# Kernel optimization log

Hardware: AMD Instinct MI355X
Metric: run time of the kernel (lower is better)

## Reference

```python
import jax, jax.numpy as jnp
from jax import lax

D_MODEL = 1024
BATCH = 8
SEQ = 4096
DEPTH = 2
DEC_BATCH = 32
DEC_SEQ = 32
PAST_LEN = 2048

CHUNK = 64
N_META = 16
Q_BLOCK = 128
N_MIXERS = 2
N_FOX = (DEPTH + 1) // 2
N_MLSTM = DEPTH // 2
FOX_HEADS = 16
FOX_HEAD_DIM = D_MODEL // FOX_HEADS
MLSTM_HEADS = 4
MLSTM_DV = D_MODEL // MLSTM_HEADS
MLSTM_DK = MLSTM_DV // 2
D_FF = 4 * D_MODEL
EPS = 1e-6
NEG = -1e30
FOX_IN = 3 * D_MODEL + FOX_HEADS
FOX_SPLITS = [D_MODEL, 2 * D_MODEL, 3 * D_MODEL]
_HK = MLSTM_HEADS * MLSTM_DK
_HV = MLSTM_HEADS * MLSTM_DV
MLSTM_IN = 2 * _HK + 2 * _HV + 2 * MLSTM_HEADS
MLSTM_SPLITS = [_HK, 2 * _HK, 2 * _HK + _HV, 2 * _HK + 2 * _HV, 2 * _HK + 2 * _HV + MLSTM_HEADS]
MLSTM_PAD = (-N_META) % CHUNK


def rmsnorm(x, g):
    xf = x.astype(jnp.float32)
    y = xf * lax.rsqrt(jnp.mean(xf * xf, axis=-1, keepdims=True) + EPS)
    return (y * g.astype(jnp.float32)).astype(x.dtype)


def sq_relu_mlp(h, w_up, w_down):
    u = jnp.einsum('btd,df->btf', h, w_up)
    return jnp.einsum('btf,fd->btd', jnp.square(jax.nn.relu(u)), w_down)


def fox_attend(q, k, v, Fq, Fk, q_offset):
    B, Tq, H, dh = q.shape
    Tk = k.shape[1]
    blk = min(Q_BLOCK, Tq)
    nb = -(-Tq // blk)
    pad = nb * blk - Tq
    qp = jnp.pad(q, ((0, 0), (0, pad), (0, 0), (0, 0)))
    Fqp = jnp.pad(Fq, ((0, 0), (0, pad), (0, 0)))
    q_blocks = qp.reshape(B, nb, blk, H, dh).transpose(1, 0, 2, 3, 4)
    F_blocks = Fqp.reshape(B, nb, blk, H).transpose(1, 0, 3, 2)
    starts = q_offset + jnp.arange(nb) * blk
    Fk_t = Fk.transpose(0, 2, 1)
    kpos = jnp.arange(Tk)
    scale = FOX_HEAD_DIM ** -0.5

    def one_block(args):
        qb, Fb, s0 = args
        qpos = s0 + jnp.arange(blk)
        logits = jnp.einsum('bqhd,bkhd->bhqk', qb, k, preferred_element_type=jnp.float32) * scale
        logits = logits + Fb[..., :, None] - Fk_t[..., None, :]
        logits = jnp.where(kpos[None, None, None, :] <= qpos[None, None, :, None], logits, -jnp.inf)
        p = jax.nn.softmax(logits, axis=-1)
        return jnp.einsum('bhqk,bkhd->bqhd', p.astype(v.dtype), v)

    out = lax.map(one_block, (q_blocks, F_blocks, starts))
    return out.transpose(1, 0, 2, 3, 4).reshape(B, nb * blk, H, dh)[:, :Tq]


def fox_mixer(h, w_in, b_f, g_q, g_k, w_out, past):
    B, T, _ = h.shape
    proj = jnp.einsum('btd,de->bte', h, w_in)
    q, k, v, f = jnp.split(proj, FOX_SPLITS, axis=-1)
    shp = (B, T, FOX_HEADS, FOX_HEAD_DIM)
    q = rmsnorm(q.reshape(shp), g_q)
    k = rmsnorm(k.reshape(shp), g_k)
    v = v.reshape(shp)
    logf = jax.nn.log_sigmoid((f + b_f).astype(jnp.float32))
    if past is None:
        k_all, v_all, logf_all, offset = k, v, logf, 0
    else:
        k_past, v_past, logf_past = past
        offset = k_past.shape[1]
        k_all = jnp.concatenate([k_past.astype(k.dtype), k], axis=1)
        v_all = jnp.concatenate([v_past.astype(v.dtype), v], axis=1)
        logf_all = jnp.concatenate([logf_past.astype(jnp.float32), logf], axis=1)
    F = jnp.cumsum(logf_all, axis=1)
    o = fox_attend(q, k_all, v_all, F[:, offset:], F, offset)
    y = jnp.einsum('bte,ed->btd', o.reshape(B, T, D_MODEL), w_out)
    return y, (k, v, logf)


def mlstm_chunkwise(q, k, v, i_pre, logf, C0, n0, m0, block):
    B, L, H, _ = q.shape
    nb = L // block

    def to_blocks(a):
        a = a.reshape((B, nb, block) + a.shape[2:])
        return jnp.moveaxis(a, (1, 3), (0, 2))

    tri = jnp.tril(jnp.ones((block, block), dtype=bool))

    def step(carry, xs):
        C, n, m = carry
        qb, kb, vb, ib, fb = xs
        b = jnp.cumsum(fb, axis=-1)
        Dm = jnp.where(tri, b[..., :, None] - b[..., None, :] + ib[..., None, :], -jnp.inf)
        inter = b + m[..., None]
        mt = jnp.maximum(inter, jnp.max(Dm, axis=-1))
        w_inter = jnp.exp(inter - mt)
        S = jnp.einsum('bhtk,bhsk->bhts', qb, kb) * jnp.exp(Dm - mt[..., None])
        num = w_inter[..., None] * jnp.einsum('bhtk,bhvk->bhtv', qb, C) + jnp.einsum('bhts,bhsv->bhtv', S, vb)
        den = w_inter * jnp.einsum('bhtk,bhk->bht', qb, n) + jnp.sum(S, axis=-1)
        h = num / jnp.maximum(jnp.abs(den), jnp.exp(-mt))[..., None]
        m_new = mt[..., -1]
        g = b[..., -1:] - b + ib
        decay = jnp.exp(b[..., -1] + m - m_new)
        wg = jnp.exp(g - m_new[..., None])
        C_new = decay[..., None, None] * C + jnp.einsum('bhs,bhsv,bhsk->bhvk', wg, vb, kb)
        n_new = decay[..., None] * n + jnp.einsum('bhs,bhsk->bhk', wg, kb)
        return (C_new, n_new, m_new), h

    xs = (to_blocks(q), to_blocks(k), to_blocks(v), to_blocks(i_pre), to_blocks(logf))
    (C, n, m), hs = lax.scan(step, (C0, n0, m0), xs)
    h = jnp.moveaxis(hs, (0, 2), (1, 3)).reshape(B, L, H, hs.shape[-1])
    return h, C, n, m


def mlstm_mixer(h, w_in, b_i, b_f, g_h, w_out, C0, n0, m0, block, pad_front):
    B, T, _ = h.shape
    H, DK, DV = MLSTM_HEADS, MLSTM_DK, MLSTM_DV
    proj = jnp.einsum('btd,de->bte', h, w_in).astype(jnp.float32)
    q, k, v, o, ig, fg = jnp.split(proj, MLSTM_SPLITS, axis=-1)
    q = q.reshape(B, T, H, DK)
    k = k.reshape(B, T, H, DK) * (DK ** -0.5)
    v = v.reshape(B, T, H, DV)
    i_pre = ig + b_i.astype(jnp.float32)
    logf = jax.nn.log_sigmoid(fg + b_f.astype(jnp.float32))
    if pad_front:
        p4 = ((0, 0), (pad_front, 0), (0, 0), (0, 0))
        p3 = ((0, 0), (pad_front, 0), (0, 0))
        q, k, v = jnp.pad(q, p4), jnp.pad(k, p4), jnp.pad(v, p4)
        i_pre = jnp.pad(i_pre, p3, constant_values=NEG)
        logf = jnp.pad(logf, p3)
    hh, C, n, m = mlstm_chunkwise(q, k, v, i_pre, logf, C0.astype(jnp.float32),
                                  n0.astype(jnp.float32), m0.astype(jnp.float32), block)
    hh = rmsnorm(hh[:, pad_front:], g_h)
    o = jax.nn.sigmoid(o.reshape(B, T, H, DV))
    y = jnp.einsum('bte,ed->btd', (hh * o).reshape(B, T, H * DV).astype(h.dtype), w_out)
    return y, (C, n, m)


def run_trunk(x, fox_past, mlstm_init, mlstm_block, mlstm_pad,
              g_mix, g_ffn, fox_w_in, fox_b_f, fox_g_q, fox_g_k, fox_w_out,
              mlstm_w_in, mlstm_b_i, mlstm_b_f, mlstm_g_h, mlstm_w_out,
              ffn_w_up, ffn_w_down, g_final):
    fox_new, mlstm_new = [], []
    for i in range(DEPTH):
        h = rmsnorm(x, g_mix[i])
        j = i // N_MIXERS
        if i % N_MIXERS == 0:
            past = None if fox_past is None else (fox_past[0][j], fox_past[1][j], fox_past[2][j])
            y, st = fox_mixer(h, fox_w_in[j], fox_b_f[j], fox_g_q[j], fox_g_k[j], fox_w_out[j], past)
            fox_new.append(st)
        else:
            y, st = mlstm_mixer(h, mlstm_w_in[j], mlstm_b_i[j], mlstm_b_f[j], mlstm_g_h[j], mlstm_w_out[j],
                                mlstm_init[0][j], mlstm_init[1][j], mlstm_init[2][j], mlstm_block, mlstm_pad)
            mlstm_new.append(st)
        x = x + y
        x = x + sq_relu_mlp(rmsnorm(x, g_ffn[i]), ffn_w_up[i], ffn_w_down[i])
    out = rmsnorm(x, g_final)
    fk = jnp.stack([s[0] for s in fox_new])
    fv = jnp.stack([s[1] for s in fox_new])
    fl = jnp.stack([s[2] for s in fox_new])
    mC = jnp.stack([s[0] for s in mlstm_new])
    mn = jnp.stack([s[1] for s in mlstm_new])
    mm = jnp.stack([s[2] for s in mlstm_new])
    return out, fk, fv, fl, mC, mn, mm


def setup_inputs(seed: int = 0) -> dict:
    key = jax.random.key(seed)
    ks = jax.random.split(key, 26)
    f32 = jnp.float32

    def nrm(k, shape, scale):
        return jax.random.normal(k, shape, f32) * scale

    H, dh = FOX_HEADS, FOX_HEAD_DIM
    MH, DK, DV = MLSTM_HEADS, MLSTM_DK, MLSTM_DV
    return {
        'x_prompt': nrm(ks[0], (BATCH, SEQ, D_MODEL), 1.0),
        'x_sample': nrm(ks[1], (DEC_BATCH, DEC_SEQ, D_MODEL), 1.0),
        'cache_fox_k': nrm(ks[2], (N_FOX, DEC_BATCH, PAST_LEN, H, dh), 1.0),
        'cache_fox_v': nrm(ks[3], (N_FOX, DEC_BATCH, PAST_LEN, H, dh), 1.0),
        'cache_fox_logf': jax.nn.log_sigmoid(3.0 + nrm(ks[4], (N_FOX, DEC_BATCH, PAST_LEN, H), 1.0)),
        'state_mlstm_C': nrm(ks[5], (N_MLSTM, DEC_BATCH, MH, DV, DK), 0.1),
        'state_mlstm_n': nrm(ks[6], (N_MLSTM, DEC_BATCH, MH, DK), 0.1),
        'state_mlstm_m': nrm(ks[7], (N_MLSTM, DEC_BATCH, MH), 1.0),
        'meta_tokens': nrm(ks[8], (N_META, D_MODEL), 1.0),
        'g_mix': 1.0 + nrm(ks[9], (DEPTH, D_MODEL), 0.02),
        'g_ffn': 1.0 + nrm(ks[10], (DEPTH, D_MODEL), 0.02),
        'fox_w_in': nrm(ks[11], (N_FOX, D_MODEL, FOX_IN), D_MODEL ** -0.5),
        'fox_b_f': 3.0 + nrm(ks[12], (N_FOX, H), 0.1),
        'fox_g_q': 1.0 + nrm(ks[13], (N_FOX, dh), 0.02),
        'fox_g_k': 1.0 + nrm(ks[14], (N_FOX, dh), 0.02),
        'fox_w_out': nrm(ks[15], (N_FOX, D_MODEL, D_MODEL), D_MODEL ** -0.5),
        'mlstm_w_in': nrm(ks[16], (N_MLSTM, D_MODEL, MLSTM_IN), D_MODEL ** -0.5),
        'mlstm_b_i': nrm(ks[17], (N_MLSTM, MH), 0.1),
        'mlstm_b_f': 3.0 + nrm(ks[18], (N_MLSTM, MH), 0.1),
        'mlstm_g_h': 1.0 + nrm(ks[19], (N_MLSTM, MH, DV), 0.02),
        'mlstm_w_out': nrm(ks[20], (N_MLSTM, MH * DV, D_MODEL), (MH * DV) ** -0.5),
        'ffn_w_up': nrm(ks[21], (DEPTH, D_MODEL, D_FF), D_MODEL ** -0.5),
        'ffn_w_down': nrm(ks[22], (DEPTH, D_FF, D_MODEL), D_FF ** -0.5),
        'g_final': 1.0 + nrm(ks[23], (D_MODEL,), 0.02),
    }

# ... rest of the reference not shown
```

## Files before the change

kernel.hip:

```cpp
#include <hip/hip_runtime.h>
#include <hip/hip_cooperative_groups.h>
#include <cstdio>
#include <cstdint>
namespace cg = cooperative_groups;

constexpr int DM = 1024, TP = 4112, NB = 8, SEQL = 4096, NMETA = 16, DB = 32, DT = 32, PAST = 2048, DFF = 4096;
constexpr int MP = NB * TP;
constexpr int MTOT = MP + DB * DT;
constexpr int MPAD = 34048;
constexpr int NIN = 3328;
constexpr int PPAD = 240;
constexpr int PLEN = 4352;
constexpr int GSLEN = 2112;
constexpr float EPSN = 1e-6f;
constexpr float LOG2E = 1.4426950408889634f;
constexpr float QSCALE = 0.125f * LOG2E;

constexpr int NWAVES = 8, NTHR = 512;
constexpr int LDS_BYTES = 147456;
constexpr size_t MiB = 1u << 20;
constexpr size_t WS_CTL = 0;
constexpr size_t WS_WFIN = 1 * MiB, WS_WFOUT = 8 * MiB, WS_WMIN = 10 * MiB, WS_WMOUT = 17 * MiB, WS_WUP0 = 19 * MiB, WS_WUP1 = 27 * MiB, WS_WDN0 = 35 * MiB, WS_WDN1 = 43 * MiB;
constexpr size_t WS_SSQ = 51 * MiB, WS_G = 54 * MiB, WS_GS = 57 * MiB, WS_GI = 62 * MiB, WS_GF = 63 * MiB, WS_HSSQ = 64 * MiB;
constexpr size_t WS_X = 74 * MiB, WS_XB = 207 * MiB;
// ... 314 lines not shown
#pragma unroll
                for (int m = 0; m < 4; ++m)
#pragma unroll
                    for (int n = 0; n < 2; ++n) acc[a][b][m][n] = (f32x4){0.f, 0.f, 0.f, 0.f};
        cur = nxt; cA = nA; cB = nB; ++ui;
        if constexpr (ALIGN_EPI) { if (wr == 1) PG8_BAR; }
    }
    PG8_WAIT_V(0);
    if constexpr (!ALIGN_EPI) { if (wr == 0) PG8_BAR; }
    PG8_BAR;
    if constexpr (Epi::AFTER_DRAIN) { E.fused(acc, cur, wr, wc, fr, fq, lds, wid, lane); S.done(cur); }
#undef PG8_SA
#undef PG8_SB
#undef PG8_STAGE
#undef PG8_LDA
#undef PG8_LDB
#undef PG8_MMA
#undef PG8_WAIT_V
#undef PG8_WAIT_L
#undef PG8_BAR
#undef PG8_SCHED
}
}

#ifndef PG8_SP2
#define PG8_SP2 true
#endif
#ifndef PG8_ALIGN
#define PG8_ALIGN true
#endif

#define LAS __attribute__((address_space(3)))
typedef unsigned short bf16;
typedef unsigned u32x4 __attribute__((ext_vector_type(4)));
typedef unsigned u32x2 __attribute__((ext_vector_type(2)));
typedef float f32x4 __attribute__((ext_vector_type(4)));
typedef float f32x16 __attribute__((ext_vector_type(16)));
typedef short bf16x8 __attribute__((ext_vector_type(8)));
typedef short v4i16_t __attribute__((ext_vector_type(4)));
typedef LAS unsigned char* lptr;
typedef const LAS unsigned char* clptr;

__device__ __forceinline__ unsigned f2bf(float f) { unsigned u = __builtin_bit_cast(unsigned, f); return (u + 0x7fffu + ((u >> 16) & 1u)) >> 16; }
__device__ __forceinline__ unsigned pk2(float lo, float hi) { return pg8::cvt_pk_bf16(lo, hi); }
__device__ __forceinline__ float bf2f(unsigned short b) { return __builtin_bit_cast(float, (unsigned)b << 16); }
__device__ __forceinline__ float wave_sum(float v) {
#pragma unroll
    for (int o = 1; o < 64; o <<= 1) v += __shfl_xor(v, o);
    return v;
}
#define LDS_WAIT() asm volatile("s_waitcnt lgkmcnt(0)" ::: "memory")
#define LDS_BARRIER() asm volatile("s_waitcnt lgkmcnt(0)\n\ts_barrier" ::: "memory")

__device__ __forceinline__ void p0_transpose_item(const float* W, int K, int N, bf16* WT, const float* g, bool foxperm, LAS float* scr, int item, int nblk, int lane) {
    const int kb = item / nblk, nb = item % nblk, k0 = 64 * kb, n0 = 32 * nb;
#pragma unroll 8
    for (int i = 0; i < 32; ++i) { const int kk = 2 * i + (lane >> 5); const int n = n0 + (lane & 31); float v = n < N ? W[(size_t)(k0 + kk) * N + n] : 0.f; if (g) v *= g[k0 + kk]; scr[kk * 33 + (lane & 31)] = v; }
    LDS_WAIT(); asm volatile("" ::: "memory");
    const int c = lane & 7;
    int prow0 = n0;
    if (foxperm) { const int l = n0 & 255; prow0 = (n0 & ~255) + 128 * ((l >> 5) & 1) + 32 * ((l >> 6) & 3); }
#pragma unroll
    for (int j = 0; j < 4; ++j) { const int n = (lane >> 3) + 8 * j; const LAS float* s = scr + (8 * c) * 33 + n;
        u32x4 o; o.x = pk2(s[0 * 33], s[1 * 33]); o.y = pk2(s[2 * 33], s[3 * 33]); o.z = pk2(s[4 * 33], s[5 * 33]); o.w = pk2(s[6 * 33], s[7 * 33]);
        *(u32x4*)(WT + (size_t)(prow0 + n) * K + k0 + 8 * c) = o; }
    LDS_WAIT(); asm volatile("" ::: "memory");
}

__device__ __forceinline__ void p0_prologue(const Args& A, lptr lds, int gw, int NGW, int wave, int lane) {
    unsigned char* ws = A.ws;
    LAS float* scr = (LAS float*)(lds + wave * 16384);
    int base = 0;
#define WJOB(Wp, K_, N_, NP_, dst_, g_, perm_) do { const int nblk = (NP_) / 32, nitems = ((K_) / 64) * nblk; int first = (gw - base) % NGW; if (first < 0) first += NGW; \
        for (int it = first; it < nitems; it += NGW) p0_transpose_item((Wp), (K_), (N_), (bf16*)(ws + (dst_)), (g_), (perm_), scr, it, nblk, lane); base = (base + nitems) % NGW; } while (0)
    WJOB(A.in[11], DM, 3088, NIN, WS_WFIN, A.in[9], true);
    WJOB(A.in[15], DM, DM, DM, WS_WFOUT, (const float*)nullptr, false);
    WJOB(A.in[16], DM, 3080, NIN, WS_WMIN, A.in[9] + DM, false);
    WJOB(A.in[20], DM, DM, DM, WS_WMOUT, A.in[19], false);
    WJOB(A.in[21], DM, DFF, DFF, WS_WUP0, A.in[10], false);
    WJOB(A.in[21] + (size_t)DM * DFF, DM, DFF, DFF, WS_WUP1, A.in[10] + DM, false);
    WJOB(A.in[22], DFF, DM, DM, WS_WDN0, (const float*)nullptr, false);
    WJOB(A.in[22] + (size_t)DFF * DM, DFF, DM, DM, WS_WDN1, (const float*)nullptr, false);
#undef WJOB
    bf16* XB = (bf16*)(ws + WS_XB); float* ssq = (float*)(ws + WS_SSQ);
    for (int row0 = gw; row0 < MPAD; row0 += 4 * NGW) {
        f32x4 v[4][4];
#pragma unroll
        for (int u = 0; u < 4; ++u) { const int row = row0 + u * NGW; const float* src = nullptr;
            if (row < MP) { const int b = row / TP, t = row - b * TP; src = t < NMETA ? A.in[8] + (size_t)t * DM : A.in[0] + ((size_t)b * SEQL + (t - NMETA)) * DM; }
            else if (row < MTOT) src = A.in[1] + (size_t)(row - MP) * DM;
#pragma unroll
            for (int j = 0; j < 4; ++j) v[u][j] = src ? *(const f32x4*)(src + 256 * j + 4 * lane) : (f32x4){0.f, 0.f, 0.f, 0.f}; }
#pragma unroll
        for (int u = 0; u < 4; ++u) { const int row = row0 + u * NGW; if (row >= MPAD) break;
            float s = 0.f;
#pragma unroll
            for (int j = 0; j < 4; ++j) { const f32x4 x = v[u][j];
                u32x2 o;
                o.x = pk2(x[0], x[1]); o.y = pk2(x[2], x[3]); *(u32x2*)(XB + (size_t)row * DM + 256 * j + 4 * lane) = o;
                s += (x[0] * x[0] + x[1] * x[1]) + (x[2] * x[2] + x[3] * x[3]); }
            s = wave_sum(s);
            if (lane < 16) ssq[(size_t)row * 16 + lane] = lane == 0 ? s : 0.f; }
    }
    { const u32x4 z = {0u, 0u, 0u, 0u}; const int nchunk = PPAD * DM * 2 / 16;
        for (int i = gw * 64 + lane; i < nchunk; i += NGW * 64) { *(u32x4*)(ws + WS_KB - (size_t)PPAD * DM * 2 + (size_t)i * 16) = z; *(u32x4*)(ws + WS_VB - (size_t)PPAD * DM * 2 + (size_t)i * 16) = z; }
        const int nch2 = (MPAD - MTOT) * DM * 2 / 16;
        for (int i = gw * 64 + lane; i < nch2; i += NGW * 64) { *(u32x4*)(ws + WS_OB + (size_t)MTOT * DM * 2 + (size_t)i * 16) = z; *(u32x4*)(ws + WS_MH + (size_t)MTOT * DM * 2 + (size_t)i * 16) = z; } }
}

__device__ __forceinline__ float wave_scan_add(float v, int lane) {
#pragma unroll
    for (int o = 1; o < 64; o <<= 1) { const float t = __shfl_up(v, o); if (lane >= o) v += t; }
    return v;
}
__device__ __forceinline__ float wave_scan_max(float v, int lane) {
#pragma unroll
    for (int o = 1; o < 64; o <<= 1) { const float t = __shfl_up(v, o); if (lane >= o) v = fmaxf(v, t); }
    return v;
}
__device__ __forceinline__ void p2_cumsum(const Args& A, int gw, int NGW, int lane) {
    float* G = (float*)(A.ws + WS_G); float* GS = (float*)(A.ws + WS_GS);
    const float* lp = A.out + O_FLP; const float* lsn = A.out + O_FLS; const float* lc = A.in[4];
    for (int it = gw; it < NB * 16 + DB * 16; it += NGW) {
        if (it < NB * 16) { const int b = it >> 4, h = it & 15; float* g = G + (size_t)it * PLEN;
            for (int i = lane; i < PPAD; i += 64) g[i] = 0.f;
            float carry = 0.f;
#pragma unroll 1
            for (int c0 = 0; c0 < 65; c0 += 13) { float v[13];
#pragma unroll
                for (int c = 0; c < 13; ++c) { const int t = 64 * (c0 + c) + lane; v[c] = t < TP ? lp[((size_t)b * TP + t) * 16 + h] : 0.f; }
#pragma unroll
                for (int c = 0; c < 13; ++c) { const int t = 64 * (c0 + c) + lane; const float x = wave_scan_add(v[c], lane) + carry; if (t < TP) g[PPAD + t] = -LOG2E * x; carry = __shfl(x, 63); } }
        } else { const int i2 = it - NB * 16, b = i2 >> 4, h = i2 & 15; float* g = GS + (size_t)i2 * GSLEN;
            float carry = 0.f;
#pragma unroll 1
            for (int c0 = 0; c0 < 33; c0 += 11) { float v[11];
#pragma unroll
                for (int c = 0; c < 11; ++c) { const int s = 64 * (c0 + c) + lane; v[c] = 0.f; if (s < PAST) v[c] = lc[((size_t)b * PAST + s) * 16 + h]; else if (s < PAST + DT) v[c] = lsn[((size_t)b * DT + (s - PAST)) * 16 + h]; }
#pragma unroll
                for (int c = 0; c < 11; ++c) { const int s = 64 * (c0 + c) + lane; const float x = wave_scan_add(v[c], lane) + carry; g[s] = s < PAST + DT ? -LOG2E * x : 0.f; carry = __shfl(x, 63); } }
        }
    }
}

__device__ __forceinline__ int crow(int r, int hi) { return (r & 3) + 8 * (r >> 2) + 4 * hi; }
__device__ __forceinline__ v4i16_t vtr(clptr p) { return __builtin_amdgcn_ds_read_tr16_b64_v4i16((LAS v4i16_t*)p); }
constexpr int AT_KSTR = 144, AT_V = 9216, AT_B = 17408, AT_BUF = 17664;

template <bool MASK>
__device__ __forceinline__ void attn_tile(clptr Kt, clptr Vt, clptr Bt, const bf16x8 (&qr)[4], f32x16& o0, f32x16& o1, float& m, float& l, int qpos, int kpos0, int kmin, int lane) {
    const int r32 = lane & 31, hi = lane >> 5;
    f32x16 p0, p1;
#pragma unroll
    for (int r = 0; r < 16; ++r) { p0[r] = 0.f; p1[r] = 0.f; }
#pragma unroll
    for (int d0 = 0; d0 < 4; ++d0) {
        const bf16x8 a0 = *(const LAS bf16x8*)(Kt + r32 * AT_KSTR + d0 * 32 + hi * 16);
        const bf16x8 a1 = *(const LAS bf16x8*)(Kt + (32 + r32) * AT_KSTR + d0 * 32 + hi * 16);
        p0 = __builtin_amdgcn_mfma_f32_32x32x16_bf16(a0, qr[d0], p0, 0, 0, 0);
        p1 = __builtin_amdgcn_mfma_f32_32x32x16_bf16(a1, qr[d0], p1, 0, 0, 0);
    }
#pragma unroll
    for (int g = 0; g < 4; ++g) { const f32x4 b0 = *(const LAS f32x4*)(Bt + (8 * g + 4 * hi) * 4), b1 = *(const LAS f32x4*)(Bt + (32 + 8 * g + 4 * hi) * 4);
#pragma unroll
        for (int i = 0; i < 4; ++i) { p0[4 * g + i] += b0[i]; p1[4 * g + i] += b1[i]; } }
    if (MASK) {
#pragma unroll
        for (int r = 0; r < 16; ++r) { const int kp = kpos0 + crow(r, hi); if (kp > qpos || kp < kmin) p0[r] = -INFINITY; if (kp + 32 > qpos || kp + 32 < kmin) p1[r] = -INFINITY; }
    }
    float mx = fmaxf(p0[0], p1[0]);
#pragma unroll
    for (int r = 1; r < 16; ++r) mx = fmaxf(mx, fmaxf(p0[r], p1[r]));
    mx = fmaxf(mx, __shfl_xor(mx, 32));
    const float mnew = fmaxf(m, mx);
    if (__any(mnew > m)) {
        const float alpha = __builtin_amdgcn_exp2f(m - mnew); m = mnew; l *= alpha;
#pragma unroll
        for (int r = 0; r < 16; ++r) { o0[r] *= alpha; o1[r] *= alpha; } }
    float ls = 0.f;
#pragma unroll
    for (int r = 0; r < 16; ++r) { p0[r] = __builtin_amdgcn_exp2f(p0[r] - m); p1[r] = __builtin_amdgcn_exp2f(p1[r] - m); ls += p0[r] + p1[r]; }
    l += ls;
    u32x4 pw[4];
#pragma unroll
    for (int i = 0; i < 4; ++i) { pw[0][i] = pk2(p0[2 * i], p0[2 * i + 1]); pw[1][i] = pk2(p0[8 + 2 * i], p0[9 + 2 * i]); pw[2][i] = pk2(p1[2 * i], p1[2 * i + 1]); pw[3][i] = pk2(p1[8 + 2 * i], p1[9 + 2 * i]); }
    const clptr vb = Vt + ((lane >> 5) * 4 + ((lane & 15) >> 2)) * 64 + (((lane >> 4) & 1) * 16 + (lane & 3) * 4) * 2;
#pragma unroll
    for (int ks = 0; ks < 4; ++ks) {
        const v4i16_t l0 = vtr(vb + ks * 1024), h0 = vtr(vb + ks * 1024 + 512), l1 = vtr(vb + 4096 + ks * 1024), h1 = vtr(vb + 4096 + ks * 1024 + 512);
        const bf16x8 v0 = {l0[0], l0[1], l0[2], l0[3], h0[0], h0[1], h0[2], h0[3]}, v1 = {l1[0], l1[1], l1[2], l1[3], h1[0], h1[1], h1[2], h1[3]};
        const bf16x8 pb = __builtin_bit_cast(bf16x8, pw[ks]);
        o0 = __builtin_amdgcn_mfma_f32_32x32x16_bf16(v0, pb, o0, 0, 0, 0);
        o1 = __builtin_amdgcn_mfma_f32_32x32x16_bf16(v1, pb, o1, 0, 0, 0);
    }
}

__device__ __forceinline__ void kv_out_rows(const bf16* KB, const bf16* VB, float* outK, float* outV, size_t wsrow0, size_t outrow0, int nrows, int h, int tid) {
    const int ch = tid & 7, tsel = (tid >> 3) & 1, r0 = tid >> 4;
    const bf16* src = (tsel ? VB : KB) + h * 64 + ch * 8; float* dst = (tsel ? outV : outK) + h * 64 + ch * 8;
    asm volatile("" ::: "memory");
#pragma unroll 1
    for (int i0 = 0; i0 < 8; i0 += 4) { u32x4 v[4];
#pragma unroll
        for (int i = 0; i < 4; ++i) { const int r = r0 + 32 * (i0 + i); v[i] = r < nrows ? *(const u32x4*)(src + (wsrow0 + r) * DM) : (u32x4){0u, 0u, 0u, 0u}; }
#pragma unroll
        for (int i = 0; i < 4; ++i) { const int r = r0 + 32 * (i0 + i); if (r < nrows) { f32x4 a, b;
            a[0] = bf2f((unsigned short)(v[i].x & 0xffffu)); a[1] = bf2f((unsigned short)(v[i].x >> 16)); a[2] = bf2f((unsigned short)(v[i].y & 0xffffu)); a[3] = bf2f((unsigned short)(v[i].y >> 16));
            b[0] = bf2f((unsigned short)(v[i].z & 0xffffu)); b[1] = bf2f((unsigned short)(v[i].z >> 16)); b[2] = bf2f((unsigned short)(v[i].w & 0xffffu)); b[3] = bf2f((unsigned short)(v[i].w >> 16));
            *(f32x4*)(dst + (outrow0 + r) * DM) = a; *(f32x4*)(dst + (outrow0 + r) * DM + 4) = b; } } }
}

constexpr float AT_SKIP_T = 40.0f;
__device__ __forceinline__ void attn_prompt_unit(int b, int h, int j, const bf16* QB, const bf16* KB, const bf16* VB, const float* G, bf16* OB, lptr lds, int tid, int w, int lane, float kb, float* outK, float* outV) {
    const int r32 = lane & 31, hi = lane >> 5;
    const int qp = 256 * j + 32 * w + r32, t = qp - PPAD; const bool qvalid = t >= 0; const bool wave_active = (256 * j + 32 * w + 31) >= PPAD;
    const size_t qrow = (size_t)b * TP + (t > 0 ? t : 0);
    bf16x8 qr[4];
#pragma unroll
    for (int d0 = 0; d0 < 4; ++d0) qr[d0] = *(const bf16x8*)(QB + qrow * DM + h * 64 + d0 * 16 + hi * 8);
    const int lrow = tid >> 3, lch = tid & 7;
    const long krow0 = (long)b * TP - PPAD + lrow;
    const bf16* kg = KB + krow0 * DM + h * 64 + lch * 8; const bf16* vg = VB + krow0 * DM + h * 64 + lch * 8; const float* gg = G + (size_t)(b * 16 + h) * PLEN;
    f32x16 o0, o1;
#pragma unroll
    for (int r = 0; r < 16; ++r) { o0[r] = 0.f; o1[r] = 0.f; }
    float m = -1e30f, l = 0.f;
    const int kt1 = 4 * j + 3, ktw = 4 * j + (w >> 1), kmin = qp >= PPAD ? PPAD : 0;
    int kt0 = 3;
    { const int ta = 3 + lane, tb = 67 + lane;
        const float g0 = gg[j == 0 ? PPAD : 256 * j], ga = ta < 4 * j ? gg[64 * ta + 63] : 3.0e38f, gb = tb < 4 * j ? gg[64 * tb + 63] : 3.0e38f;
        const float thr = g0 - 2.0f * kb - AT_SKIP_T;
        const bool sa = ga <= thr, sb = gb <= thr;
        kt0 = 3 + __popcll(__ballot(sa)) + __popcll(__ballot(sb)); }
    u32x4 kreg[2][2], vreg[2][2]; float breg[2] = {0.f, 0.f};
    LAS int* vote = (LAS int*)(lds + 4 * AT_BUF);
#define AT_LOADPAIR(S, KH) do { _Pragma("unroll") for (int i_ = 0; i_ < 2; ++i_) { const int kk_ = (KH) - i_ >= kt0 ? (KH) - i_ : kt0; kreg[S][i_] = *(const u32x4*)(kg + (size_t)kk_ * 64 * DM); vreg[S][i_] = *(const u32x4*)(vg + (size_t)kk_ * 64 * DM); } \
        if (tid < 128) { const int kk_ = (KH) - (tid >> 6) >= kt0 ? (KH) - (tid >> 6) : kt0; breg[S] = gg[kk_ * 64 + (tid & 63)]; } } while (0)
#define AT_STEP(S, KH, STEPI) { const int kh_ = (KH); const lptr base = lds + (S) * 2 * AT_BUF; \
        _Pragma("unroll") for (int i = 0; i < 2; ++i) { *(LAS u32x4*)(base + i * AT_BUF + lrow * AT_KSTR + lch * 16) = kreg[S][i]; *(LAS u32x4*)(base + i * AT_BUF + AT_V + (lch >> 2) * 4096 + lrow * 64 + (lch & 3) * 16) = vreg[S][i]; } \
        if (tid < 128) *(LAS float*)(base + (tid >> 6) * AT_BUF + AT_B + (tid & 63) * 4) = breg[S]; \
        LDS_BARRIER(); \
        if ((STEPI) > 0) { const LAS int* vp_ = vote + (((STEPI) - 1) & 1) * 8; int all_ = 1; _Pragma("unroll") for (int i = 0; i < 8; ++i) all_ &= vp_[i]; if (all_) break; } \
        if (kh_ - 4 >= kt0) AT_LOADPAIR(S, kh_ - 4); \
        int done_ = wave_active ? 0 : 1; \
        _Pragma("unroll") for (int i = 0; i < 2; ++i) { const int k2 = kh_ - i; const lptr b2 = base + i * AT_BUF; \
            if (wave_active && k2 <= ktw && k2 >= kt0) { \
                if (k2 == 3 || k2 == ktw) attn_tile<true>(b2, b2 + AT_V, b2 + AT_B, qr, o0, o1, m, l, qp, 64 * k2, kmin, lane); \
                else attn_tile<false>(b2, b2 + AT_V, b2 + AT_B, qr, o0, o1, m, l, qp, 64 * k2, kmin, lane); \
                done_ = k2 > kt0 ? (__all(kb + *(const LAS float*)(b2 + AT_B) <= m - AT_SKIP_T) ? 1 : 0) : 1; } } \
        if (lane == 0) vote[((STEPI) & 1) * 8 + w] = done_; }
    AT_LOADPAIR(0, kt1);
    if (kt1 - 2 >= kt0) AT_LOADPAIR(1, kt1 - 2);
    for (int kh = kt1, si = 0; kh >= kt0; kh -= 4, si += 2) { AT_STEP(0, kh, si) if (kh - 2 >= kt0) AT_STEP(1, kh - 2, si + 1) }
#undef AT_STEP
#undef AT_LOADPAIR
    const float lt = l + __shfl_xor(l, 32), inv = 1.0f / lt;
    if (wave_active && qvalid) { bf16* op = OB + qrow * DM + h * 64 + 4 * hi;
#pragma unroll
        for (int g = 0; g < 4; ++g) { u32x2 a, c; a.x = pk2(o0[4 * g] * inv, o0[4 * g + 1] * inv); a.y = pk2(o0[4 * g + 2] * inv, o0[4 * g + 3] * inv); c.x = pk2(o1[4 * g] * inv, o1[4 * g + 1] * inv); c.y = pk2(o1[4 * g + 2] * inv, o1[4 * g + 3] * inv);
            *(u32x2*)(op + 8 * g) = a; *(u32x2*)(op + 32 + 8 * g) = c; } }
    { const int t0 = j == 0 ? 0 : 256 * j - PPAD, nr = j == 0 ? 256 - PPAD : 256;
        kv_out_rows(KB, VB, outK, outV, (size_t)b * TP + t0, (size_t)b * TP + t0, nr, h, tid); }
    __syncthreads();
}

__device__ __forceinline__ void attn_sample_unit(int b, int h, const float* cK, const float* cV, const bf16* QB, const bf16* KB, const bf16* VB, const float* GS, bf16* OB, lptr lds, int tid, int w, int lane, float kb, float* outK, float* outV) {
    const int r32 = lane & 31, hi = lane >> 5;
    const lptr base = lds + w * AT_BUF;
    const size_t qrow = (size_t)MP + b * DT + r32;
    bf16x8 qr[4];
#pragma unroll
    for (int d0 = 0; d0 < 4; ++d0) qr[d0] = *(const bf16x8*)(QB + qrow * DM + h * 64 + d0 * 16 + hi * 8);
    f32x16 o0, o1;
#pragma unroll
    for (int r = 0; r < 16; ++r) { o0[r] = 0.f; o1[r] = 0.f; }
    float m = -1e30f, l = 0.f;
    const float* gs = GS + (size_t)(b * 16 + h) * GSLEN;
    int ti0 = 0;
    { const float thr = gs[PAST] - 2.0f * kb - AT_SKIP_T; const bool sk = lane < 32 && gs[64 * lane + 63] <= thr; ti0 = __popcll(__ballot(sk)); }
#pragma unroll 1
    for (int ti = ti0 + w; ti < 33; ti += 8) {
        const float bias_l = gs[64 * ti + lane];
        if (ti < 32) {
            const float* ck0 = cK + (((size_t)b * PAST + 64 * ti + (lane >> 4)) * 16 + h) * 64 + 4 * (lane & 15); const float* cv0 = cV + (ck0 - cK);
            const lptr kw0 = base + (lane >> 4) * AT_KSTR + (lane & 15) * 8, vw0 = base + AT_V + ((lane & 15) >> 3) * 4096 + (lane >> 4) * 64 + (lane & 7) * 8;
#pragma unroll
            for (int half = 0; half < 2; ++half) {
                f32x4 kv[8], vv[8];
#pragma unroll
                for (int i = 0; i < 8; ++i) { kv[i] = *(const f32x4*)(ck0 + (half * 32 + i * 4) * 1024); vv[i] = *(const f32x4*)(cv0 + (half * 32 + i * 4) * 1024); }
#pragma unroll
                for (int i = 0; i < 8; ++i) { u32x2 a, c; a.x = pk2(kv[i][0], kv[i][1]); a.y = pk2(kv[i][2], kv[i][3]); c.x = pk2(vv[i][0], vv[i][1]); c.y = pk2(vv[i][2], vv[i][3]);
                    *(LAS u32x2*)(kw0 + (half * 32 + i * 4) * AT_KSTR) = a; *(LAS u32x2*)(vw0 + (half * 32 + i * 4) * 64) = c; }
                asm volatile("" ::: "memory");
            }
        } else {
            const size_t off0 = ((size_t)MP + b * DT + (lane >> 3)) * DM + h * 64 + (lane & 7) * 8;
            const lptr kw0 = base + (lane >> 3) * AT_KSTR + (lane & 7) * 16, vw0 = base + AT_V + ((lane & 7) >> 2) * 4096 + (lane >> 3) * 64 + (lane & 3) * 16;
#pragma unroll
            for (int i = 0; i < 8; ++i) { const u32x4 a = *(const u32x4*)(KB + off0 + (size_t)i * 8 * DM), c = *(const u32x4*)(VB + off0 + (size_t)i * 8 * DM);
                *(LAS u32x4*)(kw0 + i * 8 * AT_KSTR) = a; *(LAS u32x4*)(vw0 + i * 8 * 64) = c; }
        }
        *(LAS float*)(base + AT_B + lane * 4) = bias_l;
        LDS_WAIT();
        if (ti < 32) attn_tile<false>(base, base + AT_V, base + AT_B, qr, o0, o1, m, l, 0, 0, 0, lane);
        else attn_tile<true>(base, base + AT_V, base + AT_B, qr, o0, o1, m, l, r32, 0, 0, lane);
        asm volatile("" ::: "memory");
    }
    const float lt = l + __shfl_xor(l, 32);
    LDS_WAIT();
    LAS float* of = (LAS float*)base;
#pragma unroll
    for (int r = 0; r < 16; ++r) { of[crow(r, hi) * 32 + r32] = o0[r]; of[(32 + crow(r, hi)) * 32 + r32] = o1[r]; }
    if (hi == 0) { of[2048 + r32] = m; of[2080 + r32] = lt; }
    __syncthreads();
    { const int q = tid & 31, dg = tid >> 5; float M = -1e30f;
#pragma unroll
        for (int ww = 0; ww < 8; ++ww) M = fmaxf(M, ((LAS float*)(lds + ww * AT_BUF))[2048 + q]);
        float L = 0.f, o[4] = {0.f, 0.f, 0.f, 0.f};
#pragma unroll
        for (int ww = 0; ww < 8; ++ww) { const LAS float* p = (LAS float*)(lds + ww * AT_BUF); const float f = __builtin_amdgcn_exp2f(p[2048 + q] - M); L += f * p[2080 + q];
#pragma unroll
            for (int i = 0; i < 4; ++i) o[i] += f * p[(4 * dg + i) * 32 + q]; }
        const float inv = 1.0f / L; u32x2 a; a.x = pk2(o[0] * inv, o[1] * inv); a.y = pk2(o[2] * inv, o[3] * inv);
        *(u32x2*)(OB + ((size_t)MP + b * DT + q) * DM + h * 64 + 4 * dg) = a; }
    kv_out_rows(KB, VB, outK, outV, (size_t)MP + b * DT, (size_t)b * DT, DT, h, tid);
    __syncthreads();
}

__device__ __forceinline__ void p3_attention(const Args& A, lptr lds, int tid, int w, int lane, int rep) {
    unsigned char* ws = A.ws;
    const bf16* QB = (const bf16*)(ws + WS_QB); const bf16* KB = (const bf16*)(ws + WS_KB); const bf16* VB = (const bf16*)(ws + WS_VB); bf16* OB = (bf16*)(ws + WS_OB);
    const float* G = (const float*)(ws + WS_G); const float* GS = (const float*)(ws + WS_GS);
    unsigned* ctr = (unsigned*)(ws + WS_CTL) + 64 * rep;
    LAS unsigned* su = (LAS unsigned*)(lds + LDS_BYTES - 64);
    constexpr int NPU = 17 * NB * 16, NSU = DB * 16, NU = NPU + NSU;
    float gqm = 0.f, gkm = 0.f;
    for (int i = 0; i < 64; ++i) { gqm = fmaxf(gqm, fabsf(A.in[13][i])); gkm = fmaxf(gkm, fabsf(A.in[14][i])); }
    const float kb = 8.0f * LOG2E * gqm * gkm * 1.02f;
    for (;;) {
        if (tid == 0) *su = atomicAdd(ctr, 1u);
        __syncthreads();
        const int u = (int)*su;
        __syncthreads();
        if (u >= NU) break;
        const bool is_s = (u % 5 == 4) && (u / 5 < NSU);
        if (is_s) { const int s = u / 5; attn_sample_unit(s >> 4, s & 15, A.in[2], A.in[3], QB, KB, VB, GS, OB, lds, tid, w, lane, kb, A.out + O_FKS, A.out + O_FVS); }
        else { const int k = u / 5, pidx = u - (k < NSU ? k : NSU); const int j = 16 - pidx / (NB * 16), bh = pidx % (NB * 16); attn_prompt_unit(bh >> 4, bh & 15, j, QB, KB, VB, G, OB, lds, tid, w, lane, kb, A.out + O_FKP, A.out + O_FVP); }
    }
#ifdef PROBE_SAMPLE
    for (;;) { if (tid == 0) *su = atomicAdd(ctr + 128, 1u); __syncthreads(); const int u = (int)*su; __syncthreads(); if (u >= NSU) break;
        attn_sample_unit(u >> 4, u & 15, A.in[2], A.in[3], QB, KB, VB, GS, OB, lds, tid, w, lane, kb, A.out + O_FKS, A.out + O_FVS); }
#endif
}

constexpr int ML_QS = 272, ML_TS = 144;
constexpr int MA_VS = 544;
constexpr int MA_Q = 0, MA_K = 17408, MA_KW = 34816, MA_V = 52224, MA_SP = 87040, MA_VEC = 96256;
__device__ __forceinline__ bf16x8 tr_frag(clptr p, int rowstride4) { const v4i16_t lo = vtr(p), hi = vtr(p + rowstride4); return (bf16x8){lo[0], lo[1], lo[2], lo[3], hi[0], hi[1], hi[2], hi[3]}; }
constexpr int NUA = NB * 4 * 65 + DB * 4;
__device__ __forceinline__ f32x4 mfma16(bf16x8 a, bf16x8 b, f32x4 c) { return __builtin_amdgcn_mfma_f32_16x16x32_bf16(a, b, c, 0, 0, 0); }

__device__ __forceinline__ void mlstm_a_phase(const Args& A, int first, int stride, lptr lds, int tid, int w, int lane) {
    unsigned char* ws = A.ws;
    u32x4 pq[2], pk[2], pv[4]; float pgi = -1e30f, pgf = 0.f;
#define MA_LOAD(UID) do { const int uid_ = (UID); const bool pr_ = uid_ < NB * 4 * 65; const int bh_ = pr_ ? uid_ / 65 : uid_ - NB * 4 * 65, c_ = pr_ ? uid_ - bh_ * 65 : 0, b_ = bh_ >> 2, h_ = bh_ & 3; \
        const size_t rb_ = pr_ ? (size_t)b_ * TP : (size_t)MP + (size_t)b_ * DT; const int t0_ = pr_ ? 64 * c_ - 48 : 0, tl_ = pr_ ? TP : DT; \
        { const int tk_ = t0_ + lane; pgi = -1e30f; pgf = 0.f; if (tk_ >= 0 && tk_ < tl_) { pgi = ((const float*)(ws + WS_GI))[(rb_ + tk_) * 4 + h_]; pgf = ((const float*)(ws + WS_GF))[(rb_ + tk_) * 4 + h_]; } } \
        _Pragma("unroll") for (int i_ = 0; i_ < 2; ++i_) { const int id_ = tid + 512 * i_, r_ = id_ >> 4, ch_ = id_ & 15; const int tk_ = t0_ + r_; pq[i_] = (u32x4){0u, 0u, 0u, 0u}; pk[i_] = (u32x4){0u, 0u, 0u, 0u}; \
            if (tk_ >= 0 && tk_ < tl_) { pq[i_] = *(const u32x4*)((const bf16*)(ws + WS_MQ) + (rb_ + tk_) * 512 + h_ * 128 + ch_ * 8); pk[i_] = *(const u32x4*)((const bf16*)(ws + WS_MK) + (rb_ + tk_) * 512 + h_ * 128 + ch_ * 8); } } \
        _Pragma("unroll") for (int i_ = 0; i_ < 4; ++i_) { const int id_ = tid + 512 * i_, r_ = id_ >> 5, ch_ = id_ & 31; const int tk_ = t0_ + r_; pv[i_] = (u32x4){0u, 0u, 0u, 0u}; \
            if (tk_ >= 0 && tk_ < tl_) pv[i_] = *(const u32x4*)((const bf16*)(ws + WS_MV) + (rb_ + tk_) * DM + h_ * 256 + ch_ * 8); } } while (0)
    if (first < NUA) MA_LOAD(first);
#pragma unroll 1
    for (int uid = first; uid < NUA; uid += stride) {
    bf16* MH = (bf16*)(ws + WS_MH);
    float* RS = (float*)(ws + WS_RS); float* NU = (float*)(ws + WS_NU); bf16* U = (bf16*)(ws + WS_U) + (size_t)uid * 32768;
    const bool prompt = uid < NB * 4 * 65; const int bh = prompt ? uid / 65 : uid - NB * 4 * 65, c = prompt ? uid - bh * 65 : 0, b = bh >> 2, h = bh & 3;
    const size_t row_base = prompt ? (size_t)b * TP : (size_t)MP + (size_t)b * DT; const int tok0 = prompt ? 64 * c - 48 : 0, tlim = prompt ? TP : DT;
    LAS float* vec = (LAS float*)(lds + MA_VEC); LAS float* v_b = vec, *v_a = vec + 64, *v_ml = vec + 128, *v_rs = vec + 192;
    const int l15 = lane & 15, lg = lane >> 4;
    const float gi = pgi, gf = pgf;
    const float bb = wave_scan_add(gf, lane), aa = gi - bb, pm = wave_scan_max(aa, lane), mloc = bb + pm;
    const float b_last = __shfl(bb, 63), ml_last = __shfl(mloc, 63), wgl = __expf(b_last + aa - ml_last);
    if (w == 0) { v_b[lane] = bb; v_a[lane] = aa; v_ml[lane] = mloc; }
    if (w == 0) { ((float*)(ws + WS_BBC))[(size_t)uid * 64 + lane] = bb; ((float*)(ws + WS_PMC))[(size_t)uid * 64 + lane] = pm; }
#pragma unroll
    for (int i = 0; i < 2; ++i) { const int id = tid + 512 * i, r = id >> 4, ch = id & 15; const int tk = tok0 + r; const bool ok = tk >= 0 && tk < tlim;
        const u32x4 q = pq[i], k = pk[i]; (void)ok;
        *(LAS u32x4*)(lds + MA_Q + r * ML_QS + ch * 16) = q; *(LAS u32x4*)(lds + MA_K + r * ML_QS + ch * 16) = k;
        const float wgr = __shfl(wgl, r); u32x4 kw;
#pragma unroll
        for (int e = 0; e < 4; ++e) kw[e] = pk2(bf2f((unsigned short)(k[e] & 0xffffu)) * wgr, bf2f((unsigned short)(k[e] >> 16)) * wgr);
        *(LAS u32x4*)(lds + MA_KW + r * ML_QS + ch * 16) = kw; }
#pragma unroll
    for (int i = 0; i < 4; ++i) { const int id = tid + 512 * i, r = id >> 5, ch = id & 31; const int tk = tok0 + r; const bool ok = tk >= 0 && tk < tlim;
        const u32x4 v = pv[i]; (void)ok;
        *(LAS u32x4*)(lds + MA_V + r * MA_VS + ch * 16) = v; }
    LDS_BARRIER();
    if (uid + stride < NUA) MA_LOAD(uid + stride);
    { const int tr = w >> 1; float rs[4] = {0.f, 0.f, 0.f, 0.f};
#pragma unroll
        for (int i = 0; i < 2; ++i) { const int tc = 2 * (w & 1) + i; f32x4 acc = {0.f, 0.f, 0.f, 0.f};
#pragma unroll
            for (int k0 = 0; k0 < 128; k0 += 32) { const bf16x8 a = *(const LAS bf16x8*)(lds + MA_Q + (16 * tr + l15) * ML_QS + (k0 + 8 * lg) * 2), bq = *(const LAS bf16x8*)(lds + MA_K + (16 * tc + l15) * ML_QS + (k0 + 8 * lg) * 2); acc = mfma16(a, bq, acc); }
            const int s = 16 * tc + l15; const float as = v_a[s];
#pragma unroll
            for (int r = 0; r < 4; ++r) { const int t = 16 * tr + 4 * lg + r; const float d = s <= t ? __expf(v_b[t] + as - v_ml[t]) : 0.f; const float sp = acc[r] * d; rs[r] += sp;
                *(LAS unsigned short*)(lds + MA_SP + t * ML_TS + s * 2) = (unsigned short)f2bf(sp); } }
#pragma unroll
        for (int r = 0; r < 4; ++r) { float x = rs[r]; x += __shfl_xor(x, 1); x += __shfl_xor(x, 2); x += __shfl_xor(x, 4); x += __shfl_xor(x, 8); if (l15 == 0) v_rs[(w & 1) * 64 + 16 * tr + 4 * lg + r] = x; } }
    const clptr vtb = lds + MA_V + (8 * lg + (l15 >> 2)) * MA_VS + (l15 & 3) * 8;
    {
        const clptr kwb = lds + MA_KW + (8 * lg + (l15 >> 2)) * ML_QS + (l15 & 3) * 8 + w * 32;
        const bf16x8 a0 = tr_frag(kwb, 4 * ML_QS), a1 = tr_frag(kwb + 32 * ML_QS, 4 * ML_QS);
#pragma unroll 4
        for (int dvt = 0; dvt < 16; ++dvt) { const bf16x8 b0 = tr_frag(vtb + dvt * 32, 4 * MA_VS), b1 = tr_frag(vtb + 32 * MA_VS + dvt * 32, 4 * MA_VS);
            f32x4 acc = {0.f, 0.f, 0.f, 0.f}; acc = mfma16(a0, b0, acc); acc = mfma16(a1, b1, acc);
            u32x2 o; o.x = pk2(acc[0], acc[1]); o.y = pk2(acc[2], acc[3]); *(u32x2*)(U + (size_t)(16 * dvt + l15) * 128 + 16 * w + 4 * lg) = o; } }
    if (tid < 128) { float x = 0.f;
#pragma unroll 8
        for (int s = 0; s < 64; ++s) x += bf2f(*(const LAS unsigned short*)(lds + MA_KW + s * ML_QS + tid * 2));
        NU[(size_t)uid * 128 + tid] = x; }
    LDS_BARRIER();
    if (tid < 64) { const int tk = tok0 + tid; if (tk >= 0 && tk < tlim) RS[(row_base + tk) * 4 + h] = v_rs[tid] + v_rs[64 + tid]; }
    {
        const int tt = w & 3; const bf16x8 b0 = *(const LAS bf16x8*)(lds + MA_SP + (16 * tt + l15) * ML_TS + (8 * lg) * 2), b1 = *(const LAS bf16x8*)(lds + MA_SP + (16 * tt + l15) * ML_TS + (32 + 8 * lg) * 2);
        const int tk = tok0 + 16 * tt + l15; const bool ok = tk >= 0 && tk < tlim; bf16* dst = MH + (row_base + (ok ? tk : 0)) * DM + h * 256 + 4 * lg;
#pragma unroll 4
// ... 417 lines not shown
```

Baseline: 2.670 ms.

## Fold bias into MFMA accumulator, use relative softmax max, fuse KV output stores

The attention tile now seeds the QK accumulator with the forget bias minus the running max, so scores arrive already shifted. The max update uses a permlane32 swap and only rescales when a score is positive. The prompt attention also writes the fp32 K/V output rows straight from the tile registers it has already loaded, instead of re-reading them in a separate pass. The first KV loads are issued before the skip-threshold computation to overlap latency. In exchange it adds stores inside the pipelined loop, and the row-coverage guard k2 >= kt0 looks like it could drop K/V outputs for tiles that are skipped.

```diff
diff --git a/kernel.hip b/kernel.hip
--- a/kernel.hip
+++ b/kernel.hip
@@ -490,7 +490,9 @@
     const int r32 = lane & 31, hi = lane >> 5;
     f32x16 p0, p1;
 #pragma unroll
-    for (int r = 0; r < 16; ++r) { p0[r] = 0.f; p1[r] = 0.f; }
+    for (int g = 0; g < 4; ++g) { const f32x4 b0 = *(const LAS f32x4*)(Bt + (8 * g + 4 * hi) * 4), b1 = *(const LAS f32x4*)(Bt + (32 + 8 * g + 4 * hi) * 4);
+#pragma unroll
+        for (int i = 0; i < 4; ++i) { p0[4 * g + i] = b0[i] - m; p1[4 * g + i] = b1[i] - m; } }
 #pragma unroll
     for (int d0 = 0; d0 < 4; ++d0) {
         const bf16x8 a0 = *(const LAS bf16x8*)(Kt + r32 * AT_KSTR + d0 * 32 + hi * 16);
@@ -498,10 +500,6 @@
         p0 = __builtin_amdgcn_mfma_f32_32x32x16_bf16(a0, qr[d0], p0, 0, 0, 0);
         p1 = __builtin_amdgcn_mfma_f32_32x32x16_bf16(a1, qr[d0], p1, 0, 0, 0);
     }
-#pragma unroll
-    for (int g = 0; g < 4; ++g) { const f32x4 b0 = *(const LAS f32x4*)(Bt + (8 * g + 4 * hi) * 4), b1 = *(const LAS f32x4*)(Bt + (32 + 8 * g + 4 * hi) * 4);
-#pragma unroll
-        for (int i = 0; i < 4; ++i) { p0[4 * g + i] += b0[i]; p1[4 * g + i] += b1[i]; } }
     if (MASK) {
 #pragma unroll
         for (int r = 0; r < 16; ++r) { const int kp = kpos0 + crow(r, hi); if (kp > qpos || kp < kmin) p0[r] = -INFINITY; if (kp + 32 > qpos || kp + 32 < kmin) p1[r] = -INFINITY; }
@@ -509,15 +507,14 @@
     float mx = fmaxf(p0[0], p1[0]);
 #pragma unroll
     for (int r = 1; r < 16; ++r) mx = fmaxf(mx, fmaxf(p0[r], p1[r]));
-    mx = fmaxf(mx, __shfl_xor(mx, 32));
-    const float mnew = fmaxf(m, mx);
-    if (__any(mnew > m)) {
-        const float alpha = __builtin_amdgcn_exp2f(m - mnew); m = mnew; l *= alpha;
-#pragma unroll
-        for (int r = 0; r < 16; ++r) { o0[r] *= alpha; o1[r] *= alpha; } }
+    { const auto rr = __builtin_amdgcn_permlane32_swap(__float_as_uint(mx), __float_as_uint(mx), false, false); mx = fmaxf(__uint_as_float(rr[0]), __uint_as_float(rr[1])); }
+    if (__any(mx > 0.f)) {
+        const float dl = fmaxf(mx, 0.f), alpha = __builtin_amdgcn_exp2f(-dl); m += dl; l *= alpha;
+#pragma unroll
+        for (int r = 0; r < 16; ++r) { o0[r] *= alpha; o1[r] *= alpha; p0[r] -= dl; p1[r] -= dl; } }
     float ls = 0.f;
 #pragma unroll
-    for (int r = 0; r < 16; ++r) { p0[r] = __builtin_amdgcn_exp2f(p0[r] - m); p1[r] = __builtin_amdgcn_exp2f(p1[r] - m); ls += p0[r] + p1[r]; }
+    for (int r = 0; r < 16; ++r) { p0[r] = __builtin_amdgcn_exp2f(p0[r]); p1[r] = __builtin_amdgcn_exp2f(p1[r]); ls += p0[r] + p1[r]; }
     l += ls;
     u32x4 pw[4];
 #pragma unroll
@@ -548,6 +545,10 @@
             *(f32x4*)(dst + (outrow0 + r) * DM) = a; *(f32x4*)(dst + (outrow0 + r) * DM + 4) = b; } } }
 }
 
+__device__ __forceinline__ void store8_f32(float* dst, const u32x4 v) {
+    *(f32x4*)dst = (f32x4){__builtin_bit_cast(float, v.x << 16), __builtin_bit_cast(float, v.x & 0xffff0000u), __builtin_bit_cast(float, v.y << 16), __builtin_bit_cast(float, v.y & 0xffff0000u)};
+    *(f32x4*)(dst + 4) = (f32x4){__builtin_bit_cast(float, v.z << 16), __builtin_bit_cast(float, v.z & 0xffff0000u), __builtin_bit_cast(float, v.w << 16), __builtin_bit_cast(float, v.w & 0xffff0000u)};
+}
 constexpr float AT_SKIP_T = 40.0f;
 __device__ __forceinline__ void attn_prompt_unit(int b, int h, int j, const bf16* QB, const bf16* KB, const bf16* VB, const float* G, bf16* OB, lptr lds, int tid, int w, int lane, float kb, float* outK, float* outV) {
     const int r32 = lane & 31, hi = lane >> 5;
@@ -562,24 +563,20 @@
     f32x16 o0, o1;
 #pragma unroll
     for (int r = 0; r < 16; ++r) { o0[r] = 0.f; o1[r] = 0.f; }
-    float m = -1e30f, l = 0.f;
+    float m = 0.f, l = 0.f;
     const int kt1 = 4 * j + 3, ktw = 4 * j + (w >> 1), kmin = qp >= PPAD ? PPAD : 0;
-    int kt0 = 3;
-    { const int ta = 3 + lane, tb = 67 + lane;
-        const float g0 = gg[j == 0 ? PPAD : 256 * j], ga = ta < 4 * j ? gg[64 * ta + 63] : 3.0e38f, gb = tb < 4 * j ? gg[64 * tb + 63] : 3.0e38f;
-        const float thr = g0 - 2.0f * kb - AT_SKIP_T;
-        const bool sa = ga <= thr, sb = gb <= thr;
-        kt0 = 3 + __popcll(__ballot(sa)) + __popcll(__ballot(sb)); }
     u32x4 kreg[2][2], vreg[2][2]; float breg[2] = {0.f, 0.f};
     LAS int* vote = (LAS int*)(lds + 4 * AT_BUF);
-#define AT_LOADPAIR(S, KH) do { _Pragma("unroll") for (int i_ = 0; i_ < 2; ++i_) { const int kk_ = (KH) - i_ >= kt0 ? (KH) - i_ : kt0; kreg[S][i_] = *(const u32x4*)(kg + (size_t)kk_ * 64 * DM); vreg[S][i_] = *(const u32x4*)(vg + (size_t)kk_ * 64 * DM); } \
-        if (tid < 128) { const int kk_ = (KH) - (tid >> 6) >= kt0 ? (KH) - (tid >> 6) : kt0; breg[S] = gg[kk_ * 64 + (tid & 63)]; } } while (0)
+#define AT_LOADPAIR(S, KH, LO) do { _Pragma("unroll") for (int i_ = 0; i_ < 2; ++i_) { const int kk_ = (KH) - i_ >= (LO) ? (KH) - i_ : (LO); kreg[S][i_] = *(const u32x4*)(kg + (size_t)kk_ * 64 * DM); vreg[S][i_] = *(const u32x4*)(vg + (size_t)kk_ * 64 * DM); } \
+        if (tid < 128) { const int kk_ = (KH) - (tid >> 6) >= (LO) ? (KH) - (tid >> 6) : (LO); breg[S] = gg[kk_ * 64 + (tid & 63)]; } } while (0)
 #define AT_STEP(S, KH, STEPI) { const int kh_ = (KH); const lptr base = lds + (S) * 2 * AT_BUF; \
         _Pragma("unroll") for (int i = 0; i < 2; ++i) { *(LAS u32x4*)(base + i * AT_BUF + lrow * AT_KSTR + lch * 16) = kreg[S][i]; *(LAS u32x4*)(base + i * AT_BUF + AT_V + (lch >> 2) * 4096 + lrow * 64 + (lch & 3) * 16) = vreg[S][i]; } \
         if (tid < 128) *(LAS float*)(base + (tid >> 6) * AT_BUF + AT_B + (tid & 63) * 4) = breg[S]; \
+        _Pragma("unroll") for (int i = 0; i < 2; ++i) { const int k2 = kh_ - i; if (k2 >= 4 * j && k2 >= kt0) { const int t_ = 64 * k2 + lrow - PPAD;     \
+            if (t_ >= 0) { const size_t o_ = ((size_t)b * TP + t_) * DM + h * 64 + lch * 8; store8_f32(outK + o_, kreg[S][i]); store8_f32(outV + o_, vreg[S][i]); } } } \
         LDS_BARRIER(); \
         if ((STEPI) > 0) { const LAS int* vp_ = vote + (((STEPI) - 1) & 1) * 8; int all_ = 1; _Pragma("unroll") for (int i = 0; i < 8; ++i) all_ &= vp_[i]; if (all_) break; } \
-        if (kh_ - 4 >= kt0) AT_LOADPAIR(S, kh_ - 4); \
+        if (kh_ - 4 >= kt0) AT_LOADPAIR(S, kh_ - 4, kt0); \
         int done_ = wave_active ? 0 : 1; \
         _Pragma("unroll") for (int i = 0; i < 2; ++i) { const int k2 = kh_ - i; const lptr b2 = base + i * AT_BUF; \
             if (wave_active && k2 <= ktw && k2 >= kt0) { \
@@ -587,8 +584,14 @@
                 else attn_tile<false>(b2, b2 + AT_V, b2 + AT_B, qr, o0, o1, m, l, qp, 64 * k2, kmin, lane); \
                 done_ = k2 > kt0 ? (__all(kb + *(const LAS float*)(b2 + AT_B) <= m - AT_SKIP_T) ? 1 : 0) : 1; } } \
         if (lane == 0) vote[((STEPI) & 1) * 8 + w] = done_; }
-    AT_LOADPAIR(0, kt1);
-    if (kt1 - 2 >= kt0) AT_LOADPAIR(1, kt1 - 2);
+    AT_LOADPAIR(0, kt1, 3);
+    if (j > 0) AT_LOADPAIR(1, kt1 - 2, 3);
+    int kt0 = 3;
+    { const int ta = 3 + lane, tb = 67 + lane;
+        const float g0 = gg[j == 0 ? PPAD : 256 * j], ga = ta < 4 * j ? gg[64 * ta + 63] : 3.0e38f, gb = tb < 4 * j ? gg[64 * tb + 63] : 3.0e38f;
+        const float thr = g0 - 2.0f * kb - AT_SKIP_T;
+        const bool sa = ga <= thr, sb = gb <= thr;
+        kt0 = 3 + __popcll(__ballot(sa)) + __popcll(__ballot(sb)); }
     for (int kh = kt1, si = 0; kh >= kt0; kh -= 4, si += 2) { AT_STEP(0, kh, si) if (kh - 2 >= kt0) AT_STEP(1, kh - 2, si + 1) }
 #undef AT_STEP
 #undef AT_LOADPAIR
@@ -597,8 +600,6 @@
 #pragma unroll
         for (int g = 0; g < 4; ++g) { u32x2 a, c; a.x = pk2(o0[4 * g] * inv, o0[4 * g + 1] * inv); a.y = pk2(o0[4 * g + 2] * inv, o0[4 * g + 3] * inv); c.x = pk2(o1[4 * g] * inv, o1[4 * g + 1] * inv); c.y = pk2(o1[4 * g + 2] * inv, o1[4 * g + 3] * inv);
             *(u32x2*)(op + 8 * g) = a; *(u32x2*)(op + 32 + 8 * g) = c; } }
-    { const int t0 = j == 0 ? 0 : 256 * j - PPAD, nr = j == 0 ? 256 - PPAD : 256;
-        kv_out_rows(KB, VB, outK, outV, (size_t)b * TP + t0, (size_t)b * TP + t0, nr, h, tid); }
     __syncthreads();
 }
 
@@ -612,7 +613,7 @@
     f32x16 o0, o1;
 #pragma unroll
     for (int r = 0; r < 16; ++r) { o0[r] = 0.f; o1[r] = 0.f; }
-    float m = -1e30f, l = 0.f;
+    float m = 0.f, l = 0.f;
     const float* gs = GS + (size_t)(b * 16 + h) * GSLEN;
     int ti0 = 0;
     { const float thr = gs[PAST] - 2.0f * kb - AT_SKIP_T; const bool sk = lane < 32 && gs[64 * lane + 63] <= thr; ti0 = __popcll(__ballot(sk)); }
```

Result: no change. 2.659 ms (-0.4%).
